# Kernel tuning notes

Measured on AMD Instinct MI355X. Metric: run time of the kernel, lower is better.

The kernel has to match this reference:

```python
import jax, jax.numpy as jnp
from jax import lax

D_MODEL = 1024
BATCH = 4
SEQ = 4096
DEPTH = 1
DEC_BATCH = 128
DEC_SEQ = 8
PAST_LEN = 16384

LRU_WIDTH = D_MODEL
LRU_BLOCKS = 16
LRU_BLOCK = LRU_WIDTH // LRU_BLOCKS
CONV_WIDTH = 4
LRU_C = 8.0
N_HEADS = 16
N_KV_HEADS = 4
HEAD_DIM = 64
GROUP = N_HEADS // N_KV_HEADS
Q_WIDTH = N_HEADS * HEAD_DIM
KV_WIDTH = N_KV_HEADS * HEAD_DIM
WINDOW = 128
ATTN_BLOCK = 128
PEER_HEADS = 8
N_KEYS = 128
N_EXPERTS = N_KEYS * N_KEYS
KEY_DIM = 128
PEER_TOPK = 16
N_ACTIVE = PEER_HEADS * PEER_TOPK
PEER_CHUNK = 128
IN_SPLITS = (LRU_WIDTH, LRU_WIDTH, Q_WIDTH, KV_WIDTH, KV_WIDTH, D_MODEL, D_MODEL)
IN_COLS = LRU_WIDTH * 2 + Q_WIDTH + KV_WIDTH * 2 + D_MODEL * 2
EPS = 1e-6
NEG_INF = -1e30


def _rmsnorm(x, g):
    xf = x.astype(jnp.float32)
    y = xf * lax.rsqrt(jnp.mean(xf * xf, axis=-1, keepdims=True) + EPS)
    return (y * g.astype(jnp.float32)).astype(x.dtype)


def _split_in(z):
    parts, start = [], 0
    for w in IN_SPLITS:
        parts.append(z[..., start:start + w])
        start += w
    return parts


def _alibi_slopes():
    return 2.0 ** (-8.0 * jnp.arange(1, N_HEADS + 1, dtype=jnp.float32) / N_HEADS)


def _causal_conv(xr, buf, w, b):
    T = xr.shape[1]
    full = jnp.concatenate([buf.astype(xr.dtype), xr], axis=1)
    y = sum(full[:, j:j + T] * w[j] for j in range(CONV_WIDTH)) + b
    return y, full[:, -(CONV_WIDTH - 1):]


def _lin_combine(left, right):
    a1, b1 = left
    a2, b2 = right
    return a1 * a2, a2 * b1 + b2


def _rglru(xc, h0, w_a, b_a, w_x, b_x, lam):
    B, T, C = xc.shape
    xb = xc.reshape(B, T, LRU_BLOCKS, LRU_BLOCK)
    r = jax.nn.sigmoid((jnp.einsum('btnj,njk->btnk', xb, w_a).reshape(B, T, C) + b_a).astype(jnp.float32))
    i = jax.nn.sigmoid((jnp.einsum('btnj,njk->btnk', xb, w_x).reshape(B, T, C) + b_x).astype(jnp.float32))
    log_a = LRU_C * r * jax.nn.log_sigmoid(lam.astype(jnp.float32))
    a = jnp.exp(log_a)
    bterm = jnp.sqrt(-jnp.expm1(2.0 * log_a)) * (i * xc.astype(jnp.float32))
    bterm = bterm.at[:, 0].add(a[:, 0] * h0.astype(jnp.float32))
    _, h = lax.associative_scan(_lin_combine, (a, bterm), axis=1)
    return h, h[:, -1]


def _window_attend(q, k, v, qpos, kpos, sinks):
    B, L, Tq = q.shape[:3]
    s = jnp.einsum('blqkgd,blskd->blkgqs', q, k).astype(jnp.float32) * (HEAD_DIM ** -0.5)
    dist = qpos[:, :, None] - kpos[:, None, :]
    valid = (dist >= 0) & (dist <= WINDOW) & (kpos[:, None, :] >= 0)
    slopes = _alibi_slopes().reshape(N_KV_HEADS, GROUP)
    s = s - slopes[None, None, :, :, None, None] * dist.astype(jnp.float32)[None, :, None, None]
    s = jnp.where(valid[None, :, None, None], s, NEG_INF)
    sink = jnp.broadcast_to(sinks.astype(jnp.float32).reshape(1, 1, N_KV_HEADS, GROUP, 1, 1), s.shape[:-1] + (1,))
    p = jax.nn.softmax(jnp.concatenate([s, sink], axis=-1), axis=-1)[..., :-1]
    o = jnp.einsum('blkgqs,blskd->blqkgd', p.astype(v.dtype), v)
    return o.reshape(B, L * Tq, Q_WIDTH)


def _band(t):
    B, S = t.shape[:2]
    tb = t.reshape(B, S // ATTN_BLOCK, ATTN_BLOCK, N_KV_HEADS, HEAD_DIM)
    prev = jnp.concatenate([jnp.zeros_like(tb[:, :1]), tb[:, :-1]], axis=1)
    return jnp.concatenate([prev, tb], axis=2)


def _peer(xn, w_query, sub_keys, expert_u, expert_v):
    B, T, D = xn.shape
    n = B * T
    xt = xn.reshape(n, D)
    qr = (xt @ w_query).reshape(n, PEER_HEADS, 2, KEY_DIM)
    s = jnp.einsum('nhpd,hpkd->nhpk', qr, sub_keys).astype(jnp.float32)
    s_top, i_top = lax.top_k(s, PEER_TOPK)
    cand = (s_top[:, :, 0, :, None] + s_top[:, :, 1, None, :]).reshape(n, PEER_HEADS, PEER_TOPK * PEER_TOPK)
    cand_idx = (i_top[:, :, 0, :, None] * N_KEYS + i_top[:, :, 1, None, :]).reshape(n, PEER_HEADS, PEER_TOPK * PEER_TOPK)
    best, pos = lax.top_k(cand, PEER_TOPK)
    idx = jnp.take_along_axis(cand_idx, pos, axis=-1).reshape(n, N_ACTIVE)
    g = jax.nn.softmax(best, axis=-1).reshape(n, N_ACTIVE).astype(xt.dtype)
    pad = (-n) % PEER_CHUNK
    xt_p = jnp.pad(xt, ((0, pad), (0, 0))).reshape(-1, PEER_CHUNK, D)
    idx_p = jnp.pad(idx, ((0, pad), (0, 0))).reshape(-1, PEER_CHUNK, N_ACTIVE)
    g_p = jnp.pad(g, ((0, pad), (0, 0))).reshape(-1, PEER_CHUNK, N_ACTIVE)

    def expert_block(args):
        xc, ic, gc = args
        act = jax.nn.gelu(jnp.einsum('cd,ced->ce', xc, expert_u[ic])) * gc
        return jnp.einsum('ce,ced->cd', act, expert_v[ic])

    out = lax.map(expert_block, (xt_p, idx_p, g_p)).reshape(-1, D)[:n]
    return out.reshape(B, T, D)


def _layer(x, conv_buf, h0, k_past, v_past, norm1_g, w_in, conv_w, conv_b, rg_w_a, rg_b_a, rg_w_x, rg_b_x,
           rg_lambda, q_norm_g, k_norm_g, attn_sinks, w_branch_lru, w_branch_attn, w_out, norm2_g,
           peer_w_query, peer_sub_keys, expert_u, expert_v):
    B, T, _ = x.shape
    xn = _rmsnorm(x, norm1_g)
    xr, gr, q, k, v, ga, gb = _split_in(xn @ w_in)
    xc, new_conv = _causal_conv(xr, conv_buf, conv_w, conv_b)
    h, h_last = _rglru(xc, h0, rg_w_a, rg_b_a, rg_w_x, rg_b_x, rg_lambda)
    lru_out = h.astype(x.dtype) * jax.nn.gelu(gr)
    q = _rmsnorm(q.reshape(B, T, N_KV_HEADS, GROUP, HEAD_DIM), q_norm_g)
    k = _rmsnorm(k.reshape(B, T, N_KV_HEADS, HEAD_DIM), k_norm_g)
    v = v.reshape(B, T, N_KV_HEADS, HEAD_DIM)
    if k_past is None:
        nb = T // ATTN_BLOCK
        start = jnp.arange(nb)[:, None] * ATTN_BLOCK
        qpos = start + jnp.arange(ATTN_BLOCK)[None]
        kpos = start - ATTN_BLOCK + jnp.arange(2 * ATTN_BLOCK)[None]
        qb = q.reshape(B, nb, ATTN_BLOCK, N_KV_HEADS, GROUP, HEAD_DIM)
        attn = _window_attend(qb, _band(k), _band(v), qpos, kpos, attn_sinks)
        new_k, new_v = k[:, -WINDOW:], v[:, -WINDOW:]
    else:
        kk = jnp.concatenate([k_past.astype(k.dtype), k], axis=1)
        vv = jnp.concatenate([v_past.astype(v.dtype), v], axis=1)
        qpos = (PAST_LEN + jnp.arange(T))[None]
        kpos = (PAST_LEN - WINDOW + jnp.arange(WINDOW + T))[None]
        attn = _window_attend(q[:, None], kk[:, None], vv[:, None], qpos, kpos, attn_sinks)
        new_k, new_v = kk[:, -WINDOW:], vv[:, -WINDOW:]
    merged = jax.nn.sigmoid(ga) * (lru_out @ w_branch_lru) + jax.nn.sigmoid(gb) * (attn @ w_branch_attn)
    hres = x + merged @ w_out
    y = hres + _peer(_rmsnorm(hres, norm2_g), peer_w_query, peer_sub_keys, expert_u, expert_v)
    return y, new_conv, h_last, new_k, new_v


def setup_inputs(seed: int = 0) -> dict:
    key = jax.random.key(seed)
    ks = jax.random.split(key, 32)
    f32 = jnp.float32
    nrm = lambda k, shape, scale: jax.random.normal(k, shape, f32) * scale
    u = jax.random.uniform(ks[14], (DEPTH, LRU_WIDTH), f32, minval=0.9, maxval=0.999)
    sg = u ** (1.0 / LRU_C)
    lam = jnp.log(sg) - jnp.log1p(-sg)
    return {
        'x_prompt': nrm(ks[0], (BATCH, SEQ, D_MODEL), 1.0),
        'x_sample': nrm(ks[1], (DEC_BATCH, DEC_SEQ, D_MODEL), 1.0),
        'cache_conv': nrm(ks[2], (DEPTH, DEC_BATCH, CONV_WIDTH - 1, LRU_WIDTH), 1.0),
        'state_lru': nrm(ks[3], (DEPTH, DEC_BATCH, LRU_WIDTH), 0.5),
        'cache_k': nrm(ks[4], (DEPTH, DEC_BATCH, WINDOW, N_KV_HEADS, HEAD_DIM), 1.0),
        'cache_v': nrm(ks[5], (DEPTH, DEC_BATCH, WINDOW, N_KV_HEADS, HEAD_DIM), 1.0),
        'norm1_g': 1.0 + nrm(ks[6], (DEPTH, D_MODEL), 0.02),
        'w_in': nrm(ks[7], (DEPTH, D_MODEL, IN_COLS), D_MODEL ** -0.5),
        'conv_w': nrm(ks[8], (DEPTH, CONV_WIDTH, LRU_WIDTH), CONV_WIDTH ** -0.5),
        'conv_b': nrm(ks[9], (DEPTH, LRU_WIDTH), 0.01),
        'rg_w_a': nrm(ks[10], (DEPTH, LRU_BLOCKS, LRU_BLOCK, LRU_BLOCK), LRU_BLOCK ** -0.5),
        'rg_b_a': nrm(ks[11], (DEPTH, LRU_WIDTH), 0.01),
        'rg_w_x': nrm(ks[12], (DEPTH, LRU_BLOCKS, LRU_BLOCK, LRU_BLOCK), LRU_BLOCK ** -0.5),
        'rg_b_x': nrm(ks[13], (DEPTH, LRU_WIDTH), 0.01),
        'rg_lambda': lam,
        'q_norm_g': 1.0 + nrm(ks[15], (DEPTH, HEAD_DIM), 0.02),
        'k_norm_g': 1.0 + nrm(ks[16], (DEPTH, HEAD_DIM), 0.02),
        'attn_sinks': nrm(ks[17], (DEPTH, N_HEADS), 0.5),
        'w_branch_lru': nrm(ks[18], (DEPTH, LRU_WIDTH, D_MODEL), LRU_WIDTH ** -0.5),
        'w_branch_attn': nrm(ks[19], (DEPTH, Q_WIDTH, D_MODEL), Q_WIDTH ** -0.5),
        'w_out': nrm(ks[20], (DEPTH, D_MODEL, D_MODEL), D_MODEL ** -0.5),
        'norm2_g': 1.0 + nrm(ks[21], (DEPTH, D_MODEL), 0.02),
        'peer_w_query': nrm(ks[22], (DEPTH, D_MODEL, PEER_HEADS * 2 * KEY_DIM), D_MODEL ** -0.5),
        'peer_sub_keys': nrm(ks[23], (DEPTH, PEER_HEADS, 2, N_KEYS, KEY_DIM), KEY_DIM ** -0.5),
        'expert_u': nrm(ks[24], (DEPTH, N_EXPERTS, D_MODEL), D_MODEL ** -0.5),
        'expert_v': nrm(ks[25], (DEPTH, N_EXPERTS, D_MODEL), 0.1),
    }


def reference(x_prompt, x_sample, cache_conv, state_lru, cache_k, cache_v, norm1_g, w_in, conv_w, conv_b,
              rg_w_a, rg_b_a, rg_w_x, rg_b_x, rg_lambda, q_norm_g, k_norm_g, attn_sinks, w_branch_lru,
              w_branch_attn, w_out, norm2_g, peer_w_query, peer_sub_keys, expert_u, expert_v):
    yp, ys = x_prompt, x_sample
    conv_p, lru_p, k_p, v_p = [], [], [], []
    conv_s, lru_s, k_s, v_s = [], [], [], []
    for l in range(DEPTH):
        lp = (norm1_g[l], w_in[l], conv_w[l], conv_b[l], rg_w_a[l], rg_b_a[l], rg_w_x[l], rg_b_x[l],
              rg_lambda[l], q_norm_g[l], k_norm_g[l], attn_sinks[l], w_branch_lru[l], w_branch_attn[l],
              w_out[l], norm2_g[l], peer_w_query[l], peer_sub_keys[l], expert_u[l], expert_v[l])
        zero_buf = jnp.zeros((yp.shape[0], CONV_WIDTH - 1, LRU_WIDTH), yp.dtype)
        zero_h = jnp.zeros((yp.shape[0], LRU_WIDTH), jnp.float32)
        yp, c, h, kw, vw = _layer(yp, zero_buf, zero_h, None, None, *lp)
        conv_p.append(c); lru_p.append(h); k_p.append(kw); v_p.append(vw)
        ys, c, h, kw, vw = _layer(ys, cache_conv[l], state_lru[l], cache_k[l], cache_v[l], *lp)
        conv_s.append(c); lru_s.append(h); k_s.append(kw); v_s.append(vw)
    new_conv_p, new_lru_p = jnp.stack(conv_p), jnp.stack(lru_p)
    new_k_p, new_v_p = jnp.stack(k_p), jnp.stack(v_p)
    new_conv_s, new_lru_s = jnp.stack(conv_s), jnp.stack(lru_s)
    new_k_s, new_v_s = jnp.stack(k_s), jnp.stack(v_s)
    return (yp, ys, new_conv_p, new_lru_p, new_k_p, new_v_p, new_conv_s, new_lru_s, new_k_s, new_v_s)
```

## Files before the change

kernel.hip:

```cpp
#include <hip/hip_runtime.h>
#include <hip/hip_cooperative_groups.h>
#include <stdint.h>
#include <cstdio>
namespace cg = cooperative_groups;

typedef unsigned short u16;
typedef __attribute__((ext_vector_type(8))) short bf16x8;
typedef __attribute__((ext_vector_type(4))) float f32x4;

constexpr int D = 1024;
constexpr int NP = 16384;
constexpr int NTOK = 17408;
constexpr int SEQ = 4096;
constexpr int MT = 136;
constexpr float EPS = 1e-6f;

constexpr size_t O_Y = 0;
constexpr size_t O_CONVP = 17825792;
constexpr size_t O_LRUP = O_CONVP + 12288;
constexpr size_t O_KP = O_LRUP + 4096;
constexpr size_t O_VP = O_KP + 131072;
constexpr size_t O_CONVS = O_VP + 131072;
constexpr size_t O_LRUS = O_CONVS + 393216;
constexpr size_t O_KS = O_LRUS + 131072;
constexpr size_t O_VS = O_KS + 4194304;

constexpr size_t W_WTIN = 0;
constexpr size_t W_WTLRU = W_WTIN + (size_t)5632 * 1024 * 2;
constexpr size_t W_WTATTN = W_WTLRU + (size_t)1024 * 1024 * 2;
constexpr size_t W_WTOUT = W_WTATTN + (size_t)1024 * 1024 * 2;
constexpr size_t W_WTQ = W_WTOUT + (size_t)1024 * 1024 * 2;
constexpr size_t W_SK = W_WTQ + (size_t)2048 * 1024 * 2;
constexpr size_t W_RGA = W_SK + (size_t)16 * 128 * 128 * 2;
constexpr size_t W_RGX = W_RGA + (size_t)65536 * 2;
constexpr size_t W_EU = W_RGX + (size_t)65536 * 2;
constexpr size_t W_EV = W_EU + (size_t)16384 * 1024;
constexpr size_t W_ESC = W_EV + (size_t)16384 * 1024;
constexpr size_t W_XN = W_ESC + (size_t)32768 * 4;
constexpr size_t W_ZA = W_XN + (size_t)NTOK * 1024 * 2;
constexpr size_t W_ZB = W_ZA + (size_t)NTOK * 2048 * 2;
constexpr size_t W_AGG = W_ZB + (size_t)NTOK * 1536 * 2;
constexpr size_t W_SSQ = W_AGG + (size_t)128 * 1024 * 2 * 4;
constexpr size_t W_BAR = W_SSQ + (size_t)NTOK * 8 * 4;
constexpr size_t W_Q = W_BAR + (size_t)3456 * 4;
constexpr size_t W_ACT = W_Q + (size_t)8 * 256;
constexpr size_t W_END = W_ACT + (size_t)NTOK * 128 * 4;

constexpr int SMEM_BYTES = 81920;

struct Params {
  const float *x_prompt, *x_sample, *cache_conv, *state_lru, *cache_k, *cache_v, *norm1_g, *w_in, *conv_w,
      *conv_b, *rg_w_a, *rg_b_a, *rg_w_x, *rg_b_x, *rg_lambda, *q_norm_g, *k_norm_g, *attn_sinks,
      *w_branch_lru, *w_branch_attn, *w_out, *norm2_g, *peer_w_query, *peer_sub_keys, *expert_u, *expert_v;
  float* out;
  char* ws;
};

typedef const __attribute__((address_space(4))) Params KParams;
__device__ __forceinline__ KParams* fresh_params() {
  unsigned long long k = (unsigned long long)__builtin_amdgcn_kernarg_segment_ptr();
  asm volatile("" : "+s"(k));
  return (KParams*)k;
}
__device__ __forceinline__ u16 f2bf(float f) {
  uint32_t u = __float_as_uint(f);
  u += 0x7FFFu + ((u >> 16) & 1u);
  return (u16)(u >> 16);
}
__device__ __forceinline__ float bf2f(u16 h) { return __uint_as_float(((uint32_t)h) << 16); }
__device__ __forceinline__ uint32_t pack2(float a, float b) {
  return (uint32_t)f2bf(a) | ((uint32_t)f2bf(b) << 16);
}
__device__ __forceinline__ uint4 pack8(const float* v) {
  uint4 o;
  o.x = pack2(v[0], v[1]); o.y = pack2(v[2], v[3]); o.z = pack2(v[4], v[5]); o.w = pack2(v[6], v[7]);
  return o;
}
__device__ __forceinline__ void unpack8(uint4 u, float* v) {
  v[0] = __uint_as_float(u.x << 16); v[1] = __uint_as_float(u.x & 0xFFFF0000u);
  v[2] = __uint_as_float(u.y << 16); v[3] = __uint_as_float(u.y & 0xFFFF0000u);
  v[4] = __uint_as_float(u.z << 16); v[5] = __uint_as_float(u.z & 0xFFFF0000u);
  v[6] = __uint_as_float(u.w << 16); v[7] = __uint_as_float(u.w & 0xFFFF0000u);
}
__device__ __forceinline__ float sigmoidf_(float x) { return 1.f / (1.f + __expf(-x)); }
__device__ __forceinline__ float gelu_tanh(float x) {
  float y = 0.7978845608028654f * (x + 0.044715f * x * x * x);
  float t = 1.f - 2.f / (__expf(2.f * y) + 1.f);
  return 0.5f * x * (1.f + t);
}
__device__ __forceinline__ uint32_t ordf(float f) {
  uint32_t u = __float_as_uint(f);
  return (u & 0x80000000u) ? ~u : (u | 0x80000000u);
}
__device__ __forceinline__ float unordf(uint32_t o) {
  uint32_t u = (o & 0x80000000u) ? (o ^ 0x80000000u) : ~o;
  return __uint_as_float(u);
}
__device__ __forceinline__ unsigned hw_xcc_id() { return (unsigned)__builtin_amdgcn_s_getreg((3 << 11) | 20) & 0xFu; }
__device__ __forceinline__ int opaque_tid() {
  int t = threadIdx.x;
  asm volatile("" : "+v"(t));
  return t;
}
__device__ __forceinline__ const float* xrow(KParams& p, int row) {
  return row < NP ? p.x_prompt + (size_t)row * D : p.x_sample + (size_t)(row - NP) * D;
}

#define INS16(T, V)                                  \
  {                                                  \
    uint32_t _v = (V);                               \
    _Pragma("unroll") for (int _q = 0; _q < 16; _q++) { \
      uint32_t _hi = max(T[_q], _v);                 \
      _v = min(T[_q], _v);                           \
      T[_q] = _hi;                                   \
    }                                                \
  }

#define CE_DESC(A_, B_) { const uint32_t _h = max(A_, B_), _l = min(A_, B_); A_ = _h; B_ = _l; }
__device__ __forceinline__ void sort16_desc(uint32_t (&t)[16]) {
#pragma unroll
  for (int k = 2; k <= 16; k <<= 1) {
#pragma unroll
    for (int j = k >> 1; j > 0; j >>= 1) {
#pragma unroll
      for (int i = 0; i < 16; i++) {
        const int l = i ^ j;
        if (l > i) {
          if ((i & k) == 0) { CE_DESC(t[i], t[l]); } else { CE_DESC(t[l], t[i]); }
        }
      }
    }
  }
}
__device__ __forceinline__ void merge16_desc(uint32_t (&T)[16], const uint32_t (&S)[16]) {
#pragma unroll
  for (int i = 0; i < 16; i++) T[i] = max(T[i], S[15 - i]);
#pragma unroll
  for (int j = 8; j > 0; j >>= 1) {
#pragma unroll
    for (int i = 0; i < 16; i++) {
      const int l = i ^ j;
      if (l > i) { CE_DESC(T[i], T[l]); }
    }
  }
}

__device__ __forceinline__ void transpose_cvt(const float* __restrict__ W, u16* __restrict__ Wt, int K, int N,
                                              size_t gtid, size_t gsz) {
  size_t total = (size_t)N * (K / 8);
  for (size_t c = gtid; c < total; c += gsz) {
    int n = (int)(c % N);
    int kg = (int)(c / N);
    float v[8];
#pragma unroll
    for (int i = 0; i < 8; i++) v[i] = W[(size_t)(kg * 8 + i) * N + n];
    *(uint4*)(Wt + (size_t)n * K + kg * 8) = pack8(v);
  }
}
__device__ __forceinline__ void plain_cvt(const float* __restrict__ S, u16* __restrict__ Dst, size_t n, size_t gtid,
                                          size_t gsz) {
  size_t total = n / 8;
  const float4* s4 = (const float4*)S;
  for (size_t c = gtid; c < total; c += gsz) {
    float4 a = s4[2 * c], b = s4[2 * c + 1];
    float v[8] = {a.x, a.y, a.z, a.w, b.x, b.y, b.z, b.w};
    *(uint4*)(Dst + c * 8) = pack8(v);
  }
}

__device__ __forceinline__ void phase0(KParams& p, char* smem) {
// ... 71 lines not shown
    }
  }
  plain_cvt(p.peer_sub_keys, (u16*)(ws + W_SK), (size_t)16 * 128 * 128, gtid, gsz);
  {
    const int lane = tid & 63;
    const int gw = (int)(gtid >> 6), nw = (int)(gsz >> 6);
    unsigned char* E8 = (unsigned char*)(ws + W_EU);
    float* ESC = (float*)(ws + W_ESC);
    for (int r = gw; r < 32768; r += nw) {
      const float* src = (r < 16384 ? p.expert_u : p.expert_v) + (size_t)(r & 16383) * 1024 + lane * 16;
      const float4 a0 = *(const float4*)src, a1 = *(const float4*)(src + 4), a2 = *(const float4*)(src + 8),
                   a3 = *(const float4*)(src + 12);
      float am = fmaxf(fmaxf(fmaxf(fabsf(a0.x), fabsf(a0.y)), fmaxf(fabsf(a0.z), fabsf(a0.w))),
                       fmaxf(fmaxf(fabsf(a1.x), fabsf(a1.y)), fmaxf(fabsf(a1.z), fabsf(a1.w))));
      am = fmaxf(am, fmaxf(fmaxf(fmaxf(fabsf(a2.x), fabsf(a2.y)), fmaxf(fabsf(a2.z), fabsf(a2.w))),
                           fmaxf(fmaxf(fabsf(a3.x), fabsf(a3.y)), fmaxf(fabsf(a3.z), fabsf(a3.w)))));
#pragma unroll
      for (int o = 32; o > 0; o >>= 1) am = fmaxf(am, __shfl_xor(am, o));
      const float sc = am > 0.f ? 224.f / am : 1.f;
      uint4 o4;
      int wv;
      wv = __builtin_amdgcn_cvt_pk_fp8_f32(a0.x * sc, a0.y * sc, 0, false);
      wv = __builtin_amdgcn_cvt_pk_fp8_f32(a0.z * sc, a0.w * sc, wv, true);
      o4.x = (uint32_t)wv;
      wv = __builtin_amdgcn_cvt_pk_fp8_f32(a1.x * sc, a1.y * sc, 0, false);
      wv = __builtin_amdgcn_cvt_pk_fp8_f32(a1.z * sc, a1.w * sc, wv, true);
      o4.y = (uint32_t)wv;
      wv = __builtin_amdgcn_cvt_pk_fp8_f32(a2.x * sc, a2.y * sc, 0, false);
      wv = __builtin_amdgcn_cvt_pk_fp8_f32(a2.z * sc, a2.w * sc, wv, true);
      o4.z = (uint32_t)wv;
      wv = __builtin_amdgcn_cvt_pk_fp8_f32(a3.x * sc, a3.y * sc, 0, false);
      wv = __builtin_amdgcn_cvt_pk_fp8_f32(a3.z * sc, a3.w * sc, wv, true);
      o4.w = (uint32_t)wv;
      if (r < 16384) *(uint4*)(E8 + (size_t)r * 1024 + lane * 16) = o4;
      else *(uint4*)(E8 + (size_t)16384 * 1024 + (size_t)(lane >> 3) * (16384 * 128) + (size_t)(r - 16384) * 128 + (lane & 7) * 16) = o4;
      if (lane == 0) ESC[r] = am > 0.f ? am * (1.f / 224.f) : 1.f;
    }
  }
}

constexpr int LDT = 72;
constexpr int CS_LD = 132;

__device__ __forceinline__ void gemm_tile(const u16* __restrict__ A, int lda, const u16* __restrict__ Bt, int ldb,
                                          int K, f32x4 (&acc)[4][4], char* smem, int tid) {
  const int lane = tid & 63, w = tid >> 6;
  const int wm = w >> 1, wn = w & 1;
  const int l15 = lane & 15, quad = lane >> 4;
  const int lr = w * 8 + (lane >> 3);
  const int lc = ((lane & 7) ^ ((lane >> 3) & 7)) * 8;
  const char* Ab = (const char*)A;
  const char* Bb = (const char*)Bt;
  const uint32_t ao = (uint32_t)(lr * lda + lc) * 2u, bo = (uint32_t)(lr * ldb + lc) * 2u;
  const uint32_t sa2 = 64u * (uint32_t)lda, sb2 = 64u * (uint32_t)ldb;
  const uint32_t kmask = (uint32_t)K - 1u, kst = (((uint32_t)blockIdx.x >> 3) * 64u) & kmask;
  char* lw = smem + w * 1024 + lane * 16;
  const int swz = l15 & 7;
  const char* Ar = smem + (wm * 64 + l15) * 128 + ((quad ^ swz) * 16);
  const char* Br = smem + 16384 + (wn * 64 + l15) * 128 + ((quad ^ swz) * 16);
  const char* Ar1 = smem + (wm * 64 + l15) * 128 + (((4 + quad) ^ swz) * 16);
  const char* Br1 = smem + 16384 + (wn * 64 + l15) * 128 + (((4 + quad) ^ swz) * 16);
#define GT_ISSUE(st, off)                                                                                   \
  {                                                                                                         \
    const uint32_t _o = (((uint32_t)(off) + kst) & kmask) * 2u;                                             \
    char* _l = lw + (st) * 32768;                                                                           \
    _Pragma("unroll") for (int j = 0; j < 4; j++) {                                                         \
      __builtin_amdgcn_global_load_lds((const unsigned*)(Ab + (size_t)(ao + j * sa2 + _o)), (unsigned*)(_l + j * 4096), 16, 0, 0);          \
      __builtin_amdgcn_global_load_lds((const unsigned*)(Bb + (size_t)(bo + j * sb2 + _o)), (unsigned*)(_l + 16384 + j * 4096), 16, 0, 0);  \
    }                                                                                                       \
  }
#define GT_MMA(st)                                                                                          \
  {                                                                                                         \
    const char* _ar = Ar + (st) * 32768; const char* _br = Br + (st) * 32768;                               \
    const char* _ar1 = Ar1 + (st) * 32768; const char* _br1 = Br1 + (st) * 32768;                           \
    bf16x8 a0[4], b0[4], a1[4], b1[4];                                                                      \
    _Pragma("unroll") for (int i = 0; i < 4; i++) {                                                         \
      a0[i] = *(const bf16x8*)(_ar + i * 2048);                                                             \
      b0[i] = *(const bf16x8*)(_br + i * 2048);                                                             \
    }                                                                                                       \
    _Pragma("unroll") for (int i = 0; i < 4; i++) {                                                         \
      a1[i] = *(const bf16x8*)(_ar1 + i * 2048);                                                            \
      b1[i] = *(const bf16x8*)(_br1 + i * 2048);                                                            \
    }                                                                                                       \
    _Pragma("unroll") for (int i = 0; i < 4; i++)                                                           \
      _Pragma("unroll") for (int j = 0; j < 4; j++)                                                         \
        acc[i][j] = __builtin_amdgcn_mfma_f32_16x16x32_bf16(a0[i], b0[j], acc[i][j], 0, 0, 0);              \
    _Pragma("unroll") for (int i = 0; i < 4; i++)                                                           \
      _Pragma("unroll") for (int j = 0; j < 4; j++)                                                         \
        acc[i][j] = __builtin_amdgcn_mfma_f32_16x16x32_bf16(a1[i], b1[j], acc[i][j], 0, 0, 0);              \
  }
  __syncthreads();
  GT_ISSUE(0, 0);
  for (int k0 = 0; k0 < K; k0 += 128) {
    asm volatile("s_waitcnt vmcnt(0) lgkmcnt(0)" ::: "memory");
    __builtin_amdgcn_s_barrier();
    asm volatile("" ::: "memory");
    GT_ISSUE(1, k0 + 64);
    GT_MMA(0);
    asm volatile("s_waitcnt vmcnt(0) lgkmcnt(0)" ::: "memory");
    __builtin_amdgcn_s_barrier();
    asm volatile("" ::: "memory");
    if (k0 + 128 < K) GT_ISSUE(0, k0 + 128);
    GT_MMA(1);
  }
#undef GT_ISSUE
#undef GT_MMA
}

__device__ __forceinline__ void tile_map(int it, int total, int NT, int& mt, int& nt, int vb) {
  const int G = gridDim.x;
  int T = it;
  {
    const int round = it / G;
    if (round * G + G <= total) T = round * G + vb;
  }
  const int g = T / (8 * NT), r = T - g * (8 * NT);
  nt = r >> 3;
  mt = g * 8 + (r & 7);
}

__device__ __forceinline__ void zero_acc(f32x4 (&acc)[4][4]) {
#pragma unroll
  for (int i = 0; i < 4; i++)
#pragma unroll
    for (int j = 0; j < 4; j++) acc[i][j] = (f32x4){0.f, 0.f, 0.f, 0.f};
}

__device__ __forceinline__ void acc_to_cs(const f32x4 (&acc)[4][4], float* Cs, int tid) {
  const int lane = tid & 63, w = tid >> 6;
  const int wm = w >> 1, wn = w & 1;
  const int l15 = lane & 15, quad = lane >> 4;
#pragma unroll
  for (int i = 0; i < 4; i++)
#pragma unroll
    for (int j = 0; j < 4; j++)
#pragma unroll
      for (int e = 0; e < 4; e++)
        Cs[(wm * 64 + i * 16 + quad * 4 + e) * CS_LD + wn * 64 + j * 16 + l15] = acc[i][j][e];
}

__device__ __forceinline__ void phase_g1(KParams& p, char* smem, int vb) {
  const int tid = opaque_tid();
  u16* As = (u16*)smem;
  u16* Bs = As + 2 * 128 * LDT;
  float* Cs = (float*)smem;
  const u16* XN = (const u16*)(p.ws + W_XN);
  const u16* WT = (const u16*)(p.ws + W_WTIN);
  for (int t = blockIdx.x; t < MT * 44; t += gridDim.x) {
    int mt, nt;
    tile_map(t, MT * 44, 44, mt, nt, vb);
    f32x4 acc[4][4];
    zero_acc(acc);
    gemm_tile(XN + (size_t)mt * 128 * 1024, 1024, WT + (size_t)nt * 128 * 1024, 1024, 1024, acc, smem, tid);
    __syncthreads();
    acc_to_cs(acc, Cs, tid);
    __syncthreads();
    const int n0 = nt * 128;
    u16* dst;
    int ldd, col;
    if (n0 < 2048) { dst = (u16*)(p.ws + W_ZA); ldd = 2048; col = n0; }
    else if (n0 < 3584) { dst = (u16*)(p.ws + W_ZB); ldd = 1536; col = n0 - 2048; }
    else { dst = (u16*)p.out; ldd = 2048; col = n0 - 3584; }
    const int cc = (tid & 15) * 8;
#pragma unroll
    for (int i = 0; i < 8; i++) {
      const int r = (tid >> 4) + 16 * i;
      float4 a = *(const float4*)(Cs + r * CS_LD + cc), b = *(const float4*)(Cs + r * CS_LD + cc + 4);
      float v[8] = {a.x, a.y, a.z, a.w, b.x, b.y, b.z, b.w};
      *(uint4*)(dst + (size_t)(mt * 128 + r) * ldd + col + cc) = pack8(v);
    }
    __syncthreads();
  }
// ... 234 lines not shown
      float y[8];
#pragma unroll
      for (int i = 0; i < 8; i++) y[i] = cbias[i];
#pragma unroll
      for (int d = 0; d < 4; d++) {
        float xv[8];
        if (t - d >= 0) {
          unpack8(*(const uint4*)(ZA + (size_t)(grow - d) * 2048 + cb + ch * 8), xv);
        } else if (sample) {
          const int bb = (m0 - NP + r) >> 3;
          const float* src = p.cache_conv + ((size_t)bb * 3 + (3 + t - d)) * 1024 + cb + ch * 8;
          float4 a = *(const float4*)src, b4 = *(const float4*)(src + 4);
          xv[0] = a.x; xv[1] = a.y; xv[2] = a.z; xv[3] = a.w; xv[4] = b4.x; xv[5] = b4.y; xv[6] = b4.z; xv[7] = b4.w;
        } else {
#pragma unroll
          for (int i = 0; i < 8; i++) xv[i] = 0.f;
        }
#pragma unroll
        for (int i = 0; i < 8; i++) y[i] += cw[3 - d][i] * xv[i];
        if (d == 0 && mode == 1) {
          if (!sample) {
            if ((mt & 31) == 31 && r >= 125) {
              float* dst = p.out + O_CONVP + ((size_t)(mt >> 5) * 3 + (r - 125)) * 1024 + cb + ch * 8;
              *(float4*)dst = make_float4(xv[0], xv[1], xv[2], xv[3]);
              *(float4*)(dst + 4) = make_float4(xv[4], xv[5], xv[6], xv[7]);
            }
          } else if (t >= 5) {
            const int bb = (m0 - NP + r) >> 3;
            float* dst = p.out + O_CONVS + ((size_t)bb * 3 + (t - 5)) * 1024 + cb + ch * 8;
            *(float4*)dst = make_float4(xv[0], xv[1], xv[2], xv[3]);
            *(float4*)(dst + 4) = make_float4(xv[4], xv[5], xv[6], xv[7]);
          }
        }
      }
      *(float4*)(xcF + r * XC_LD + ch * 8) = make_float4(y[0], y[1], y[2], y[3]);
      *(float4*)(xcF + r * XC_LD + ch * 8 + 4) = make_float4(y[4], y[5], y[6], y[7]);
    }
  }
  __syncthreads();
  {
    const u16* RA = (const u16*)(p.ws + W_RGA) + nb * 4096;
    const u16* RX = (const u16*)(p.ws + W_RGX) + nb * 4096;
    f32x4 aR[2][4], aI[2][4];
#pragma unroll
    for (int i = 0; i < 2; i++)
#pragma unroll
      for (int j = 0; j < 4; j++) { aR[i][j] = (f32x4){0.f, 0.f, 0.f, 0.f}; aI[i][j] = (f32x4){0.f, 0.f, 0.f, 0.f}; }
#pragma unroll
    for (int ks = 0; ks < 2; ks++) {
      bf16x8 a[2];
#pragma unroll
      for (int i = 0; i < 2; i++) {
        const float* src = xcF + (w * 32 + i * 16 + l15) * XC_LD + ks * 32 + quad * 8;
        float4 x0 = *(const float4*)src, x1 = *(const float4*)(src + 4);
        float v[8] = {x0.x, x0.y, x0.z, x0.w, x1.x, x1.y, x1.z, x1.w};
        uint4 u = pack8(v);
        a[i] = __builtin_bit_cast(bf16x8, u);
      }
#pragma unroll
      for (int j = 0; j < 4; j++) {
        bf16x8 ba = *(const bf16x8*)(RA + (j * 16 + l15) * 64 + ks * 32 + quad * 8);
        bf16x8 bx = *(const bf16x8*)(RX + (j * 16 + l15) * 64 + ks * 32 + quad * 8);
#pragma unroll
        for (int i = 0; i < 2; i++) {
          aR[i][j] = __builtin_amdgcn_mfma_f32_16x16x32_bf16(a[i], ba, aR[i][j], 0, 0, 0);
          aI[i][j] = __builtin_amdgcn_mfma_f32_16x16x32_bf16(a[i], bx, aI[i][j], 0, 0, 0);
        }
      }
    }
#pragma unroll
    for (int j = 0; j < 4; j++) {
      const int c = cb + j * 16 + l15;
      const float ba = p.rg_b_a[c], bx = p.rg_b_x[c];
      const float ls = -log1pf(__expf(-p.rg_lambda[c]));
#pragma unroll
      for (int i = 0; i < 2; i++)
#pragma unroll
        for (int e = 0; e < 4; e++) {
          const int row = w * 32 + i * 16 + quad * 4 + e;
          const float rg = sigmoidf_(aR[i][j][e] + ba);
          const float ig = sigmoidf_(aI[i][j][e] + bx);
          const float la = 8.f * rg * ls;
          const float av = __expf(la);
          const float mult = sqrtf(fmaxf(-expm1f(2.f * la), 0.f));
          const int idx = row * XC_LD + j * 16 + l15;
          const float xv = xcF[idx];
          aL[idx] = av;
          xcF[idx] = mult * ig * xv;
        }
    }
  }
  __syncthreads();
  const int c = cb + lane;
  float* carL = aggL + 512;
  if (!sample) {
    float* AGGP = (float*)(p.ws + W_AGG);
    float* AGGH = AGGP + 128 * 1024;
    const int chunk = mt & 31, base = mt - chunk;
    if (mode == 1) {
      float Pq[8], Hq[8];
#pragma unroll
      for (int k = 0; k < 8; k++) {
        const int q = w * 8 + k;
        const bool ok = q < chunk;
        Pq[k] = ok ? AGGP[(base + q) * 1024 + c] : 1.f;
        Hq[k] = ok ? AGGH[(base + q) * 1024 + c] : 0.f;
      }
      float Pc = 1.f, hc = 0.f;
#pragma unroll
      for (int k = 0; k < 8; k++) { hc = Pq[k] * hc + Hq[k]; Pc *= Pq[k]; }
      carL[(w * 64 + lane) * 2] = Pc;
      carL[(w * 64 + lane) * 2 + 1] = hc;
    }
    float P = 1.f, h = 0.f;
#pragma unroll 8
    for (int rr = 0; rr < 32; rr++) {
      const float av = aL[(w * 32 + rr) * XC_LD + lane], bv = xcF[(w * 32 + rr) * XC_LD + lane];
      h = av * h + bv;
      P *= av;
    }
    aggL[(w * 64 + lane) * 2] = P;
    aggL[(w * 64 + lane) * 2 + 1] = h;
    __syncthreads();
    if (mode == 0) {
      if (w == 0) {
        float Pt = 1.f, ht = 0.f;
#pragma unroll
        for (int q = 0; q < 4; q++) {
          const float Pq = aggL[(q * 64 + lane) * 2], hq = aggL[(q * 64 + lane) * 2 + 1];
          ht = Pq * ht + hq;
          Pt *= Pq;
        }
        AGGP[mt * 1024 + c] = Pt;
        AGGH[mt * 1024 + c] = ht;
      }
    } else {
      float hin = 0.f;
#pragma unroll
      for (int q = 0; q < 4; q++) hin = carL[(q * 64 + lane) * 2] * hin + carL[(q * 64 + lane) * 2 + 1];
      for (int q = 0; q < w; q++) hin = aggL[(q * 64 + lane) * 2] * hin + aggL[(q * 64 + lane) * 2 + 1];
      float hh = hin;
#pragma unroll 8
      for (int rr = 0; rr < 32; rr++) {
        const int row = w * 32 + rr;
        const float av = aL[row * XC_LD + lane], bv = xcF[row * XC_LD + lane];
        hh = av * hh + bv;
        xcF[row * XC_LD + lane] = hh;
      }
      if (chunk == 31 && w == 3) p.out[O_LRUP + (size_t)(mt >> 5) * 1024 + c] = hh;
    }
  } else {
    float hh = 0.f;
    float h0v[4];
#pragma unroll
    for (int k = 0; k < 4; k++) h0v[k] = p.state_lru[(size_t)(((m0 - NP + w * 32) >> 3) + k) * 1024 + c];
#pragma unroll
    for (int rr = 0; rr < 32; rr++) {
      const int row = w * 32 + rr;
      const int bb = (m0 - NP + row) >> 3;
      const int t = row & 7;
      if (t == 0) hh = h0v[rr >> 3];
      const float av = aL[row * XC_LD + lane], bv = xcF[row * XC_LD + lane];
      hh = av * hh + bv;
      xcF[row * XC_LD + lane] = hh;
      if (t == 7) p.out[O_LRUS + (size_t)bb * 1024 + c] = hh;
    }
  }
// ... 289 lines not shown
    {
      const uint4* hp = (const uint4*)(HG + (size_t)tok * 1024 + lane * 16);
      unpack8(hp[0], xh);
      unpack8(hp[1], xh + 8);
#pragma unroll
      for (int i = 0; i < 16; i++) xh[i] *= rs;
    }
    const int iA = IDX[(size_t)tok * 128 + lane], iB = IDX[(size_t)tok * 128 + 64 + lane];
    const float gA = GW[(size_t)tok * 128 + lane] * ESC[16384 + iA], gB = GW[(size_t)tok * 128 + 64 + lane] * ESC[16384 + iB];
    const float suA = ESC[iA], suB = ESC[iB];
    float dA = 0.f, dB = 0.f;
#pragma unroll 2
    for (int bb = 0; bb < 16; bb++) {
      const int isrc = bb < 8 ? iA : iB;
      float d[8];
      uint4 ur[8];
#pragma unroll
      for (int k = 0; k < 8; k++) {
        const int id = __builtin_amdgcn_readlane(isrc, (bb & 7) * 8 + k);
        ur[k] = *(const uint4*)(EU + (size_t)id * 1024 + lane * 16);
      }
#pragma unroll
      for (int k = 0; k < 8; k++) {
        float uv[16];
        dec16(ur[k], uv);
        float sacc = 0.f;
#pragma unroll
        for (int i = 0; i < 16; i++) sacc += xh[i] * uv[i];
        d[k] = sacc;
      }
      float e4[4], e2[2], e1;
#pragma unroll
      for (int i = 0; i < 4; i++) {
        const float keep = b0 ? d[2 * i + 1] : d[2 * i];
        const float send = b0 ? d[2 * i] : d[2 * i + 1];
        e4[i] = keep + __shfl_xor(send, 1);
      }
#pragma unroll
      for (int i = 0; i < 2; i++) {
        const float keep = b1 ? e4[2 * i + 1] : e4[2 * i];
        const float send = b1 ? e4[2 * i] : e4[2 * i + 1];
        e2[i] = keep + __shfl_xor(send, 2);
      }
      {
        const float keep = b2 ? e2[1] : e2[0];
        const float send = b2 ? e2[0] : e2[1];
        e1 = keep + __shfl_xor(send, 4);
      }
      e1 += __shfl_xor(e1, 8);
      e1 += __shfl_xor(e1, 16);
      e1 += __shfl_xor(e1, 32);
      const bool mine = (lane >> 3) == (bb & 7);
      if (bb < 8) dA = mine ? e1 : dA; else dB = mine ? e1 : dB;
    }
    const float actA = gelu_tanh(dA * suA) * gA, actB = gelu_tanh(dB * suB) * gB;
    float* ACT = (float*)(p.ws + W_ACT);
    ACT[(size_t)tok * 128 + lane] = actA;
    ACT[(size_t)tok * 128 + 64 + lane] = actB;
  }
}

__device__ __forceinline__ void phase7b(KParams& p) {
  const int tid = opaque_tid(), lane = tid & 63;
  const char* IDXb = (const char*)(p.ws + W_XN);
  const char* ACTb = (const char*)(p.ws + W_ACT);
  const char* EVb = (const char*)(p.ws + W_EV);
  char* Yb = (char*)(p.out + O_Y);
  unsigned* Q = (unsigned*)(p.ws + W_Q);
  const int esub = lane >> 3, c = lane & 7;
  const int pref = (int)(hw_xcc_id() & 7u);
  const int b3 = (lane >> 3) & 1, b4 = (lane >> 4) & 1, b5 = (lane >> 5) & 1;
  const uint32_t lane4 = (uint32_t)lane * 4u;
  const uint32_t yl = (uint32_t)(c * 16 + b3 * 8 + b4 * 4 + b5 * 2) * 4u;
  for (int k = 0; k < 8; k++) {
    const int sl = (pref + k) & 7;
    const char* Vs = EVb + (size_t)sl * (16384 * 128);
    const uint32_t vl = (uint32_t)c * 16u;
    for (;;) {
      unsigned it = 0;
      if (lane == 0) it = atomicAdd(Q + sl * 64, 1u);
      it = (unsigned)__builtin_amdgcn_readfirstlane((int)it);
      if (it >= (unsigned)(NTOK / 8)) break;
      const int tok0 = (int)it * 8;
#pragma unroll 2
      for (int t = 0; t < 8; t++) {
        const int tok = tok0 + t;
        const char* ib = IDXb + (size_t)tok * 512;
        const char* ab = ACTb + (size_t)tok * 512;
        char* yb = Yb + (size_t)tok * 4096 + sl * 512;
        const int idA = *(const int*)(ib + lane4), idB = *(const int*)(ib + 256 + lane4);
        const float acA = *(const float*)(ab + lane4), acB = *(const float*)(ab + 256 + lane4);
        const float2 yv = *(const float2*)(yb + yl);
        float o[16];
#pragma unroll
        for (int q = 0; q < 16; q++) o[q] = 0.f;
#pragma unroll
        for (int hf = 0; hf < 2; hf++) {
          uint4 vr[8];
#pragma unroll
          for (int i = 0; i < 8; i++) {
            const uint32_t id = (uint32_t)__shfl(hf ? idB : idA, i * 8 + esub);
            vr[i] = *(const uint4*)(Vs + (id * 128u + vl));
          }
#pragma unroll
          for (int i = 0; i < 8; i++) {
            float vv[16];
            dec16(vr[i], vv);
            const float a = __shfl(hf ? acB : acA, i * 8 + esub);
#pragma unroll
            for (int q = 0; q < 16; q++) o[q] += a * vv[q];
          }
        }
        float r8[8], r4[4], r2[2];
#pragma unroll
        for (int q = 0; q < 8; q++) {
          const float keep = b3 ? o[q + 8] : o[q];
          const float send = b3 ? o[q] : o[q + 8];
          r8[q] = keep + __shfl_xor(send, 8);
        }
#pragma unroll
        for (int q = 0; q < 4; q++) {
          const float keep = b4 ? r8[q + 4] : r8[q];
          const float send = b4 ? r8[q] : r8[q + 4];
          r4[q] = keep + __shfl_xor(send, 16);
        }
#pragma unroll
        for (int q = 0; q < 2; q++) {
          const float keep = b5 ? r4[q + 2] : r4[q];
          const float send = b5 ? r4[q] : r4[q + 2];
          r2[q] = keep + __shfl_xor(send, 32);
        }
        float2 h = yv;
        h.x += r2[0];
        h.y += r2[1];
        *(float2*)(yb + yl) = h;
      }
    }
  }
}

#define XB_TMO      128
#define XB_XCNT(j)  (256  + 64 * (j))
#define XB_XSUB(j)  (1280 + 64 * (j))
#define XB_XGEN(j)  (2304 + 64 * (j))
#define XB_TOP      3328
#define XB_TOPGEN   3392
#define XCD_BAR_WORDS 3456
#define XB_SPIN_CAP (1u << 18)
#define LAS __attribute__((address_space(3)))
__device__ __forceinline__ unsigned xb_ld(unsigned* p) { return __hip_atomic_load(p, __ATOMIC_RELAXED, __HIP_MEMORY_SCOPE_AGENT); }
__device__ __forceinline__ unsigned xb_add(unsigned* p, unsigned v) { return __hip_atomic_fetch_add(p, v, __ATOMIC_RELAXED, __HIP_MEMORY_SCOPE_AGENT); }
__device__ __forceinline__ unsigned xb_xcc_id() { return (unsigned)__builtin_amdgcn_s_getreg((3 << 11) | 20) & 0xFu; }
#define XB_SPIN(cond, bar) do { unsigned _sp = 0; while (cond) { __builtin_amdgcn_s_sleep(1); \
    if ((++_sp & 255u) == 0u) { if (xb_ld(&(bar)[XB_TMO])) break; if (_sp > XB_SPIN_CAP) { atomicAdd(&(bar)[XB_TMO], 1u); break; } } } } while (0)
struct XcdBarrier { unsigned* bar; unsigned x; volatile LAS unsigned* st; };
__device__ __forceinline__ XcdBarrier xcd_barrier_post(unsigned* bar, volatile LAS unsigned* st) {
  XcdBarrier b; b.bar = bar; b.x = xb_xcc_id(); b.st = st;
  if (threadIdx.x == 0) st[2] = xb_add(&bar[XB_XCNT(b.x)], 1u);
  return b;
}
__device__ __forceinline__ void xcd_barrier_complete(unsigned* bar, unsigned x, unsigned& nloc, unsigned& nx) {
  const unsigned G = gridDim.x * gridDim.y * gridDim.z;
  unsigned sum, cnt, mine, sp = 0u;
  for (;;) {
    sum = 0u; cnt = 0u; mine = 0u;
#pragma unroll
    for (unsigned j = 0; j < 16; ++j) { const unsigned c = xb_ld(&bar[XB_XCNT(j)]); sum += c; cnt += (c > 0u) ? 1u : 0u; mine = (j == x) ? c : mine; }
    if (sum == G) break;
    __builtin_amdgcn_s_sleep(1);
    if ((++sp & 255u) == 0u) { if (xb_ld(&bar[XB_TMO])) break; if (sp > XB_SPIN_CAP) { atomicAdd(&bar[XB_TMO], 1u); break; } }
  }
  nloc = mine > 0u ? mine : 1u; nx = cnt > 0u ? cnt : 1u;
}
__device__ __forceinline__ void xcd_barrier(const XcdBarrier& b) {
  asm volatile("s_waitcnt vmcnt(0)" ::: "memory");
  __syncthreads();
  if (threadIdx.x == 0) {
    unsigned* bar = b.bar;
    __builtin_amdgcn_s_waitcnt(0);
    unsigned nloc = b.st[0], nx = b.st[1];
    if (nloc == 0u) { xcd_barrier_complete(bar, b.x, nloc, nx); b.st[0] = nloc; b.st[1] = nx; }
    const unsigned old = xb_add(&bar[XB_XSUB(b.x)], 1u);
    const unsigned gen = old / nloc;
    if (old + 1u == (gen + 1u) * nloc) {
      __builtin_amdgcn_fence(__ATOMIC_RELEASE, "agent");
      asm volatile("s_waitcnt vmcnt(0)" ::: "memory");
      const unsigned og = xb_add(&bar[XB_TOP], 1u);
      const unsigned tg = og / nx;
      if (og + 1u == (tg + 1u) * nx) xb_add(&bar[XB_TOPGEN], 1u);
      else XB_SPIN(xb_ld(&bar[XB_TOPGEN]) == tg, bar);
      __builtin_amdgcn_fence(__ATOMIC_ACQUIRE, "agent");
      xb_add(&bar[XB_XGEN(b.x)], 1u);
      asm volatile("s_waitcnt vmcnt(0)" ::: "memory");
    } else {
      XB_SPIN(xb_ld(&bar[XB_XGEN(b.x)]) == gen, bar);
      __builtin_amdgcn_fence(__ATOMIC_ACQUIRE, "agent");
      asm volatile("s_waitcnt vmcnt(0)" ::: "memory");
    }
  }
  __syncthreads();
}

#ifndef REP_MASK
#define REP_MASK 0
#endif
#define REPS(k) for (int _rep = 0; _rep < (((REP_MASK) >> (k)) & 1) + 1; _rep++)
__global__ void __launch_bounds__(256, 2) fwd_megakernel(Params p_) {
  extern __shared__ __attribute__((aligned(16))) char smem[];
  cg::grid_group grid = cg::this_grid();
  if (p_.ws == nullptr) grid.sync();
  volatile LAS unsigned* xst = (volatile LAS unsigned*)(smem + SMEM_BYTES - 16);
  if (threadIdx.x == 0) { xst[0] = 0u; xst[1] = 0u; xst[2] = 0u; xst[3] = 0u; }
  __syncthreads();
  const XcdBarrier xb = xcd_barrier_post((unsigned*)(p_.ws + W_BAR), xst);
  REPS(0) { phase0(*fresh_params(), smem); xcd_barrier(xb); }
  if (threadIdx.x == 0) {
    unsigned* bar = (unsigned*)(p_.ws + W_BAR);
    const unsigned per = gridDim.x >> 3;
// ... 50 lines not shown
```

Measured before the change: 1.459 ms.

## Use hardware bf16 pack, fast reciprocals, MFMA priority, and prefetch PEER token metadata

```diff
diff --git a/kernel.hip b/kernel.hip
--- a/kernel.hip
+++ b/kernel.hip
@@ -69,7 +69,9 @@
 }
 __device__ __forceinline__ float bf2f(u16 h) { return __uint_as_float(((uint32_t)h) << 16); }
 __device__ __forceinline__ uint32_t pack2(float a, float b) {
-  return (uint32_t)f2bf(a) | ((uint32_t)f2bf(b) << 16);
+  uint32_t r;
+  asm("v_cvt_pk_bf16_f32 %0, %1, %2" : "=v"(r) : "v"(a), "v"(b));
+  return r;
 }
 __device__ __forceinline__ uint4 pack8(const float* v) {
   uint4 o;
@@ -82,10 +84,10 @@
   v[4] = __uint_as_float(u.z << 16); v[5] = __uint_as_float(u.z & 0xFFFF0000u);
   v[6] = __uint_as_float(u.w << 16); v[7] = __uint_as_float(u.w & 0xFFFF0000u);
 }
-__device__ __forceinline__ float sigmoidf_(float x) { return 1.f / (1.f + __expf(-x)); }
+__device__ __forceinline__ float sigmoidf_(float x) { return __builtin_amdgcn_rcpf(1.f + __expf(-x)); }
 __device__ __forceinline__ float gelu_tanh(float x) {
   float y = 0.7978845608028654f * (x + 0.044715f * x * x * x);
-  float t = 1.f - 2.f / (__expf(2.f * y) + 1.f);
+  float t = 1.f - 2.f * __builtin_amdgcn_rcpf(__expf(2.f * y) + 1.f);
   return 0.5f * x * (1.f + t);
 }
 __device__ __forceinline__ uint32_t ordf(float f) {
@@ -323,12 +325,14 @@
       a1[i] = *(const bf16x8*)(_ar1 + i * 2048);                                                            \
       b1[i] = *(const bf16x8*)(_br1 + i * 2048);                                                            \
     }                                                                                                       \
+    __builtin_amdgcn_s_setprio(1);                                                                          \
     _Pragma("unroll") for (int i = 0; i < 4; i++)                                                           \
       _Pragma("unroll") for (int j = 0; j < 4; j++)                                                         \
         acc[i][j] = __builtin_amdgcn_mfma_f32_16x16x32_bf16(a0[i], b0[j], acc[i][j], 0, 0, 0);              \
     _Pragma("unroll") for (int i = 0; i < 4; i++)                                                           \
       _Pragma("unroll") for (int j = 0; j < 4; j++)                                                         \
         acc[i][j] = __builtin_amdgcn_mfma_f32_16x16x32_bf16(a1[i], b1[j], acc[i][j], 0, 0, 0);              \
+    __builtin_amdgcn_s_setprio(0);                                                                          \
   }
   __syncthreads();
   GT_ISSUE(0, 0);
@@ -729,7 +733,10 @@
           const float ig = sigmoidf_(aI[i][j][e] + bx);
           const float la = 8.f * rg * ls;
           const float av = __expf(la);
-          const float mult = sqrtf(fmaxf(-expm1f(2.f * la), 0.f));
+          const float x2 = 2.f * la;
+          const float emt = -x2 * (1.f + x2 * (0.5f + x2 * (0.16666667f + x2 * (0.041666668f + x2 * 0.008333334f))));
+          const float em = x2 > -0.25f ? emt : 1.f - __expf(x2);
+          const float mult = __builtin_amdgcn_sqrtf(fmaxf(em, 0.f));
           const int idx = row * XC_LD + j * 16 + l15;
           const float xv = xcF[idx];
           aL[idx] = av;
@@ -1185,15 +1192,24 @@
       it = (unsigned)__builtin_amdgcn_readfirstlane((int)it);
       if (it >= (unsigned)(NTOK / 8)) break;
       const int tok0 = (int)it * 8;
-#pragma unroll 2
+      const char* ib = IDXb + (size_t)tok0 * 512;
+      const char* ab = ACTb + (size_t)tok0 * 512;
+      char* yb = Yb + (size_t)tok0 * 4096 + sl * 512;
+      int nidA = *(const int*)(ib + lane4), nidB = *(const int*)(ib + 256 + lane4);
+      float nacA = *(const float*)(ab + lane4), nacB = *(const float*)(ab + 256 + lane4);
+      float2 nyv = *(const float2*)(yb + yl);
+#pragma unroll 1
       for (int t = 0; t < 8; t++) {
-        const int tok = tok0 + t;
-        const char* ib = IDXb + (size_t)tok * 512;
-        const char* ab = ACTb + (size_t)tok * 512;
-        char* yb = Yb + (size_t)tok * 4096 + sl * 512;
-        const int idA = *(const int*)(ib + lane4), idB = *(const int*)(ib + 256 + lane4);
-        const float acA = *(const float*)(ab + lane4), acB = *(const float*)(ab + 256 + lane4);
-        const float2 yv = *(const float2*)(yb + yl);
+        const int idA = nidA, idB = nidB;
+        const float acA = nacA, acB = nacB;
+        const float2 yv = nyv;
+        char* ybt = yb;
+        if (t < 7) {
+          ib += 512; ab += 512; yb += 4096;
+          nidA = *(const int*)(ib + lane4); nidB = *(const int*)(ib + 256 + lane4);
+          nacA = *(const float*)(ab + lane4); nacB = *(const float*)(ab + 256 + lane4);
+          nyv = *(const float2*)(yb + yl);
+        }
         float o[16];
 #pragma unroll
         for (int q = 0; q < 16; q++) o[q] = 0.f;
@@ -1236,7 +1252,7 @@
         float2 h = yv;
         h.x += r2[0];
         h.y += r2[1];
-        *(float2*)(yb + yl) = h;
+        *(float2*)(ybt + yl) = h;
       }
     }
   }
```

Result: faster. 1.379 ms (-5.5%).
